# Performance work log

Hardware: AMD Instinct MI355X
Metric: run time of the kernel (lower is better)

The kernel has to match this reference:

```python
"""Hybrid decoder block: parallel retention + chunked spatial-gating branches with a Griffin-style sigmoid-gated merge, plus Gemma-3n-style per-layer input embeddings.

Inputs:
  x           (BATCH, SEQ, D_MODEL)              residual stream
  p           (DEPTH, BATCH, SEQ, PLE_DIM)       per-layer input embeddings
  w_in        (DEPTH, D_MODEL, IN_WIDTH)         single combined input projection
  w_ret_out   (DEPTH, RET_WIDTH, D_MODEL)        retention branch -> D_MODEL
  w_sgu_out   (DEPTH, SGU_WIDTH, D_MODEL)        spatial-gating branch -> D_MODEL
  w_out       (DEPTH, D_MODEL, D_MODEL)          shared output projection
  sgu_ws      (DEPTH, SGU_GROUPS, CHUNK, CHUNK)  per-group position-mixing matrices (causally masked)
  sgu_bs      (DEPTH, SGU_GROUPS, CHUNK)         per-group per-position spatial bias
  w_ple_gate  (DEPTH, D_MODEL, D_MODEL)          per-layer-embedding gate from residual
  w_ple_proj  (DEPTH, PLE_DIM, D_MODEL)          per-layer-embedding projection
  g_mixer     (DEPTH, D_MODEL)                   pre-mixer RMSNorm gain
  g_ple       (DEPTH, D_MODEL)                   RMSNorm gain for the embedding gate input
  g_final     (D_MODEL,)                         final RMSNorm gain
Output: (BATCH, SEQ, D_MODEL)
"""
import jax, jax.numpy as jnp
from jax import lax
import numpy as np

D_MODEL = 1024
BATCH = 16
SEQ = 4096
DEPTH = 1

PLE_DIM = 256
CHUNK = 128
RET_HEADS = 4
RET_V_DIM = D_MODEL // RET_HEADS
RET_QK_DIM = RET_V_DIM // 2
RET_WIDTH = RET_HEADS * RET_V_DIM
SGU_GROUPS = 4
SGU_WIDTH = D_MODEL
SGU_GROUP_DIM = SGU_WIDTH // SGU_GROUPS
ROPE_BASE = 10000.0
NORM_EPS = 1e-6
GN_EPS = 1e-5
IN_SPLITS = (RET_HEADS * RET_QK_DIM, RET_HEADS * RET_QK_DIM, RET_WIDTH, RET_WIDTH,
             SGU_WIDTH, SGU_WIDTH, SGU_WIDTH, D_MODEL, D_MODEL)
IN_WIDTH = sum(IN_SPLITS)


def rms_norm(x, g):
    xf = x.astype(jnp.float32)
    y = xf * lax.rsqrt(jnp.mean(xf * xf, axis=-1, keepdims=True) + NORM_EPS)
    return (y * g.astype(jnp.float32)).astype(x.dtype)


def unit_norm(x, eps):
    xf = x.astype(jnp.float32)
    mu = jnp.mean(xf, axis=-1, keepdims=True)
    var = jnp.mean(jnp.square(xf - mu), axis=-1, keepdims=True)
    return ((xf - mu) * lax.rsqrt(var + eps)).astype(x.dtype)


def rotary(x):
    s, d = x.shape[1], x.shape[-1]
    half = d // 2
    inv = ROPE_BASE ** (-jnp.arange(half, dtype=jnp.float32) / half)
    ang = jnp.arange(s, dtype=jnp.float32)[:, None] * inv[None, :]
    cos = jnp.cos(ang)[None, :, None, :].astype(x.dtype)
    sin = jnp.sin(ang)[None, :, None, :].astype(x.dtype)
    x1, x2 = x[..., :half], x[..., half:]
    return jnp.concatenate([x1 * cos - x2 * sin, x2 * cos + x1 * sin], axis=-1)


def retention(q, k, v):
    '''Chunkwise-recurrent multi-scale retention. q,k: (B,S,H,dk), v: (B,S,H,dv) -> (B,S,H,dv).'''
    b, s, h, dk = q.shape
    dv = v.shape[-1]
    n = s // CHUNK
    log_g = jnp.log(1.0 - 2.0 ** (-5.0 - jnp.arange(h, dtype=jnp.float32)))
    idx = jnp.arange(CHUNK, dtype=jnp.float32)
    diff = idx[:, None] - idx[None, :]
    decay_in = jnp.where(diff[None] >= 0,
                         jnp.exp(jnp.maximum(diff, 0.0)[None] * log_g[:, None, None]),
                         0.0).astype(q.dtype)
    zeta = jnp.exp((CHUNK - 1.0 - idx)[:, None] * log_g[None, :]).astype(q.dtype)
    xi = jnp.exp((idx + 1.0)[:, None] * log_g[None, :]).astype(q.dtype)
    chunk_decay = jnp.exp(CHUNK * log_g).astype(v.dtype)

    qc = (q * (dk ** -0.5)).reshape(b, n, CHUNK, h, dk)
    kc = k.reshape(b, n, CHUNK, h, dk)
    vc = v.reshape(b, n, CHUNK, h, dv)

    scores = jnp.einsum('bnihd,bnjhd->bnhij', qc, kc) * decay_in
    inner = jnp.einsum('bnhij,bnjhe->bnihe', scores, vc)

    kv = jnp.einsum('bnjhd,bnjhe->nbhde', kc * zeta[:, :, None], vc)

    def step(state, kv_n):
        return kv_n + chunk_decay[None, :, None, None] * state, state

    _, prev = lax.scan(step, jnp.zeros_like(kv[0]), kv)
    cross = jnp.einsum('bnihd,nbhde->bnihe', qc * xi[:, :, None], prev)
    return (inner + cross).reshape(b, s, h, dv)


def spatial_gating(u, v, ws, bs):
    '''Chunked causal gMLP spatial gating: u * (W_s v + b) within 128-position chunks.
    u, v: (B,S,SGU_WIDTH); ws: (G,C,C); bs: (G,C).'''
    b, s, _ = u.shape
    n = s // CHUNK
    v = unit_norm(v, GN_EPS).reshape(b, n, CHUNK, SGU_GROUPS, SGU_GROUP_DIM)
    ws_causal = ws * jnp.tril(jnp.ones((CHUNK, CHUNK), ws.dtype))[None]
    mixed = jnp.einsum('gij,bnjgd->bnigd', ws_causal, v) + bs.T[None, None, :, :, None]
    return u * mixed.reshape(b, s, SGU_WIDTH)


def setup_inputs(seed: int = 0) -> dict:
    key = jax.random.key(seed)
    ks = jax.random.split(key, 13)
    f32 = jnp.float32
    nrm = lambda k, shape, scale: jax.random.normal(k, shape, f32) * scale
    return {
        'x': jax.random.normal(ks[0], (BATCH, SEQ, D_MODEL), f32),
        'p': jax.random.normal(ks[1], (DEPTH, BATCH, SEQ, PLE_DIM), f32),
        'w_in': nrm(ks[2], (DEPTH, D_MODEL, IN_WIDTH), D_MODEL ** -0.5),
        'w_ret_out': nrm(ks[3], (DEPTH, RET_WIDTH, D_MODEL), RET_WIDTH ** -0.5),
        'w_sgu_out': nrm(ks[4], (DEPTH, SGU_WIDTH, D_MODEL), SGU_WIDTH ** -0.5),
        'w_out': nrm(ks[5], (DEPTH, D_MODEL, D_MODEL), D_MODEL ** -0.5),
        'sgu_ws': nrm(ks[6], (DEPTH, SGU_GROUPS, CHUNK, CHUNK), CHUNK ** -0.5),
        'sgu_bs': 1.0 + nrm(ks[7], (DEPTH, SGU_GROUPS, CHUNK), 0.01),
        'w_ple_gate': nrm(ks[8], (DEPTH, D_MODEL, D_MODEL), D_MODEL ** -0.5),
        'w_ple_proj': nrm(ks[9], (DEPTH, PLE_DIM, D_MODEL), PLE_DIM ** -0.5),
        'g_mixer': 1.0 + nrm(ks[10], (DEPTH, D_MODEL), 0.05),
        'g_ple': 1.0 + nrm(ks[11], (DEPTH, D_MODEL), 0.05),
        'g_final': 1.0 + nrm(ks[12], (D_MODEL,), 0.05),
    }


def reference(x, p, w_in, w_ret_out, w_sgu_out, w_out, sgu_ws, sgu_bs,
              w_ple_gate, w_ple_proj, g_mixer, g_ple, g_final):
    b, s, _ = x.shape
    split_at = np.cumsum(IN_SPLITS)[:-1].tolist()
    for i in range(DEPTH):
        h = rms_norm(x, g_mixer[i])
        proj = jnp.einsum('bsd,de->bse', h, w_in[i])
        q, k, v, ret_gate, su, sv, sgu_gate, merge_ret, merge_sgu = jnp.split(proj, split_at, axis=-1)

        q = rotary(q.reshape(b, s, RET_HEADS, RET_QK_DIM))
        k = rotary(k.reshape(b, s, RET_HEADS, RET_QK_DIM))
        ret = retention(q, k, v.reshape(b, s, RET_HEADS, RET_V_DIM))
        ret = unit_norm(ret, GN_EPS).reshape(b, s, RET_WIDTH) * jax.nn.silu(ret_gate)

        sgu = spatial_gating(jax.nn.gelu(su, approximate=False), jax.nn.gelu(sv, approximate=False),
                             sgu_ws[i], sgu_bs[i]) * jax.nn.silu(sgu_gate)

        merged = (jax.nn.sigmoid(merge_ret) * jnp.einsum('bse,ed->bsd', ret, w_ret_out[i])
                  + jax.nn.sigmoid(merge_sgu) * jnp.einsum('bse,ed->bsd', sgu, w_sgu_out[i]))
        x = x + jnp.einsum('bsd,de->bse', merged, w_out[i])

        ple_gate = jax.nn.sigmoid(jnp.einsum('bsd,de->bse', rms_norm(x, g_ple[i]), w_ple_gate[i]))
        x = x + ple_gate * jnp.einsum('bsp,pd->bsd', p[i], w_ple_proj[i])
    return rms_norm(x, g_final)
```

## Files before the change

kernel.hip:

```cpp
#include <hip/hip_runtime.h>
#include <hip/hip_cooperative_groups.h>
#include <cstdio>
namespace cg = cooperative_groups;

#define LAS __attribute__((address_space(3)))
typedef unsigned short bf16_t;
typedef short bf16x8 __attribute__((ext_vector_type(8)));
typedef float f32x4 __attribute__((ext_vector_type(4)));
typedef float f32x2 __attribute__((ext_vector_type(2)));
typedef unsigned u32x4 __attribute__((ext_vector_type(4)));
typedef unsigned u32x2 __attribute__((ext_vector_type(2)));

constexpr int T_ALL = 65536, DM = 1024, NSL = 2, TS = T_ALL / NSL, BSL = 16 / NSL;
constexpr int NTHR = 512;
constexpr int LDS_STAGE = 131072, LDS_BYTES = LDS_STAGE + 16;
constexpr size_t MiB = 1ull << 20;
constexpr size_t UB = (size_t)TS * 1024 * 2;
constexpr size_t WS_WIN = 0, WS_WR = 16 * MiB, WS_WS = 18 * MiB, WS_WO = 20 * MiB, WS_WG = 22 * MiB, WS_WPP = 24 * MiB, WS_WC = 24 * MiB + 512 * 1024,
                 WS_COS = 25 * MiB, WS_SIN = 26 * MiB, WS_RSQ1 = 27 * MiB, WS_RSQ2 = 27 * MiB + 256 * 1024, WS_BAR = 28 * MiB,
                 WS_H = 32 * MiB, WS_PB = 160 * MiB, WS_SL = 192 * MiB;
constexpr size_t WS_QK = WS_SL, WS_V = WS_SL + UB, WS_SV = WS_SL + 2 * UB, WS_RG2 = WS_SL + 3 * UB, WS_UG2 = WS_SL + 5 * UB, WS_MR2 = WS_SL + 7 * UB, WS_MS2 = WS_SL + 9 * UB,
                 WS_PP = WS_SL + 11 * UB, WS_END = WS_SL + 13 * UB;
static_assert(WS_END == 1024 * MiB, "workspace map");

// ... 112 lines not shown
            PG8_WAIT_V(6); PG8_BAR; PG8_MMA(1, 1, At, B1); PG8_BAR;
            PG8_LDB(B0, 1, 0); PG8_SCHED; PG8_LDA(At, 1, 0); PG8_STAGE(PG8_SA(0, 1), a2 + hstep, voffA);
            PG8_WAIT_L(8); PG8_BAR; PG8_WAIT_L(0); PG8_MMA(0, 0, At, B0); PG8_BAR; PG8_SCHED;
            PG8_LDB(B1, 1, 1); PG8_STAGE(PG8_SB(1, 0), b3, voffB);
            PG8_BAR; PG8_WAIT_L(0); PG8_MMA(0, 1, At, B1); PG8_BAR;
            PG8_LDA(At, 1, 1); PG8_STAGE(PG8_SA(1, 0), a3, voffA);
            PG8_BAR; PG8_WAIT_L(0); PG8_MMA(1, 0, At, B0); PG8_BAR; PG8_SCHED;
            PG8_STAGE(PG8_SB(1, 1), b3 + hstep, voffB);
            PG8_WAIT_V(6); PG8_BAR; PG8_MMA(1, 1, At, B1); PG8_BAR;
        }
        {
            int epm = cur.pm, epn = cur.pn, efr = fr, efq = fq; asm volatile("" : "+s"(epm), "+s"(epn), "+v"(efr), "+v"(efq));
            const Unit eu{epm, epn, cur.part};
            E(acc, eu, wr, wc, efr, efq);
        }
        if (!has_next) break;
        if (!E.keep(cur)) {
#pragma unroll
            for (int a = 0; a < 2; ++a)
#pragma unroll
                for (int b = 0; b < 2; ++b)
#pragma unroll
                    for (int m = 0; m < 4; ++m)
#pragma unroll
                        for (int n = 0; n < 2; ++n) acc[a][b][m][n] = (f32x4){0.f, 0.f, 0.f, 0.f};
        }
        cur = nxt; cA = nA; cB = nB; ++ui;
    }
    PG8_WAIT_V(0);
    if (wr == 0) PG8_BAR;
    PG8_BAR;
#undef PG8_SA
#undef PG8_SB
#undef PG8_STAGE
#undef PG8_LDA
#undef PG8_LDB
#undef PG8_MMA
#undef PG8_WAIT_V
#undef PG8_WAIT_L
#undef PG8_BAR
#undef PG8_SCHED
}
}
using pg8::Unit;
typedef f32x4 AccT[2][2][4][2];

__device__ __forceinline__ u32x4 pack8(f32x4 a, f32x4 b) { u32x4 w; w.x = cvt_pk_bf16(a[0], a[1]); w.y = cvt_pk_bf16(a[2], a[3]); w.z = cvt_pk_bf16(b[0], b[1]); w.w = cvt_pk_bf16(b[2], b[3]); return w; }
__device__ __forceinline__ u32x2 pack4(f32x4 a) { u32x2 w; w.x = cvt_pk_bf16(a[0], a[1]); w.y = cvt_pk_bf16(a[2], a[3]); return w; }
__device__ __forceinline__ void unpack8(u32x4 w, f32x4& a, f32x4& b) { a = (f32x4){bf_lo(w.x), bf_hi(w.x), bf_lo(w.y), bf_hi(w.y)}; b = (f32x4){bf_lo(w.z), bf_hi(w.z), bf_lo(w.w), bf_hi(w.w)}; }
__device__ __forceinline__ f32x4 unpack4(u32x2 w) { return (f32x4){bf_lo(w.x), bf_hi(w.x), bf_lo(w.y), bf_hi(w.y)}; }

struct Epi1 {
    static constexpr bool PERM = true;
    bf16_t *QK, *UG; const float* cs; const float* sn; int sl; float* svs;
    __device__ __forceinline__ bool keep(const Unit&) const { return false; }
    __device__ __forceinline__ void operator()(AccT& acc, const Unit& u, int wr, int wc, int fr, int fq) const {
        const int pn = u.pn, cl = wc * 32 + 8 * fq, row0 = u.pm * 256 + wr * 64 + fr;
        if (pn < 4) {
            const int isk = pn >> 1, t = pn & 1, head = 2 * t + (cl >> 6), dim0 = cl & 63;
            const float sc = isk ? 1.0f : 0.08838834764831845f;
            bf16_t* base = QK + isk * 512 + head * 128 + dim0;
            f32x4 tb[2][2][4];
#define ROT_LD(b, buf) do { _Pragma("unroll") for (int mm = 0; mm < 2; ++mm) { const int pos_ = (row0 + ((b) >> 1) * 128 + (((b) & 1) * 2 + mm) * 16) & 4095; \
                tb[buf][mm][0] = *(const f32x4*)(cs + pos_ * 64 + dim0); tb[buf][mm][1] = *(const f32x4*)(cs + pos_ * 64 + dim0 + 4); \
                tb[buf][mm][2] = *(const f32x4*)(sn + pos_ * 64 + dim0); tb[buf][mm][3] = *(const f32x4*)(sn + pos_ * 64 + dim0 + 4); } } while (0)
            ROT_LD(0, 0);
#pragma unroll
            for (int b = 0; b < 4; ++b) {
                if (b + 1 < 4) ROT_LD(b + 1, (b + 1) & 1);
#pragma unroll
                for (int mm = 0; mm < 2; ++mm) {
                    const int ai = b >> 1, m = (b & 1) * 2 + mm, row = row0 + ai * 128 + m * 16;
                    const f32x4 c0 = tb[b & 1][mm][0], c1 = tb[b & 1][mm][1], s0 = tb[b & 1][mm][2], s1 = tb[b & 1][mm][3];
                    const f32x4 x1a = acc[ai][0][m][0], x1b = acc[ai][0][m][1], x2a = acc[ai][1][m][0], x2b = acc[ai][1][m][1];
                    const f32x4 o1a = (x1a * c0 - x2a * s0) * sc, o1b = (x1b * c1 - x2b * s1) * sc, o2a = (x2a * c0 + x1a * s0) * sc, o2b = (x2b * c1 + x1b * s1) * sc;
                    *(u32x4*)(base + (size_t)row * 1024) = pack8(o1a, o1b);
                    *(u32x4*)(base + (size_t)row * 1024 + 64) = pack8(o2a, o2b);
                }
            }
#undef ROT_LD
        } else if (pn >= 12 && pn < 20) {
            bf16_t* base = UG + 128 * (pn - 12) + cl;
#pragma unroll
            for (int ai = 0; ai < 2; ++ai)
#pragma unroll
                for (int m = 0; m < 4; ++m) {
                    const int row = row0 + ai * 128 + m * 16;
                    const f32x4 ua = gelu4(acc[ai][0][m][0]), ub = gelu4(acc[ai][0][m][1]);
                    const f32x4 ga = acc[ai][1][m][0], gb = acc[ai][1][m][1];
                    *(u32x4*)(base + (size_t)row * 1024) = pack8(ua * ga * sig4(ga), ub * gb * sig4(gb));
                }
        } else if (pn < 8) {
            bf16_t* vt = QK + (size_t)TS * 1024;
#pragma unroll
            for (int ai = 0; ai < 2; ++ai)
#pragma unroll
                for (int m = 0; m < 4; ++m) {
                    const int e = ai * 128 + wr * 64 + m * 16 + fr;
#pragma unroll
                    for (int bj = 0; bj < 2; ++bj)
                        *(u32x4*)(vt + (((size_t)(u.pm * 2 + bj) * 4 + (pn - 4)) * 256 + e) * 128 + cl) = pack8(acc[ai][bj][m][0], acc[ai][bj][m][1]);
                }
        } else {
            const int act = pn < 8 ? 0 : pn < 12 ? 1 : pn < 24 ? 2 : 3;
            const int bidx = pn < 8 ? 1 : pn < 12 ? 3 + sl : pn < 24 ? 2 : pn < 28 ? 7 + sl : 9 + sl;
            const int tl = pn < 8 ? pn - 4 : pn < 12 ? pn - 8 : pn < 24 ? pn - 20 : pn < 28 ? pn - 24 : pn - 28;
            bf16_t* base = QK + (size_t)bidx * ((size_t)TS * 1024) + tl * 256 + cl;
#pragma unroll
            for (int ai = 0; ai < 2; ++ai)
#pragma unroll
                for (int m = 0; m < 4; ++m) {
                    const int row = row0 + ai * 128 + m * 16; float ssum = 0.f, ssq = 0.f;
#pragma unroll
                    for (int bj = 0; bj < 2; ++bj) {
                        f32x4 a = acc[ai][bj][m][0], b = acc[ai][bj][m][1];
                        if (act == 1) { a = a * sig4(a); b = b * sig4(b); }
                        else if (act == 2) { a = gelu4(a); b = gelu4(b);
                            ssum += ((a[0] + a[1]) + (a[2] + a[3])) + ((b[0] + b[1]) + (b[2] + b[3]));
                            ssq += ((a[0] * a[0] + a[1] * a[1]) + (a[2] * a[2] + a[3] * a[3])) + ((b[0] * b[0] + b[1] * b[1]) + (b[2] * b[2] + b[3] * b[3])); }
                        else if (act == 3) { a = sig4(a); b = sig4(b); }
                        *(u32x4*)(base + (size_t)row * 1024 + bj * 128) = pack8(a, b);
                    }
                    if (act == 2) {
                        ssum += __shfl_xor(ssum, 16); ssum += __shfl_xor(ssum, 32); ssq += __shfl_xor(ssq, 16); ssq += __shfl_xor(ssq, 32);
                        if (fq == 0) *(f32x2*)(svs + (size_t)row * 32 + tl * 8 + wc * 2) = (f32x2){ssum, ssq};
                    }
                }
        }
    }
};
struct Epi6 {
    static constexpr bool PERM = true;
    const bf16_t* MR; const bf16_t* MS; bf16_t* O;
    __device__ __forceinline__ bool keep(const Unit& u) const { return u.part == 0; }
    __device__ __forceinline__ void operator()(AccT& acc, const Unit& u, int wr, int wc, int fr, int fq) const {
        const int row0 = u.pm * 256 + wr * 64 + fr, col0 = u.pn * 256 + wc * 32 + 8 * fq;
        u32x4 sb[4][2], rb[4][2];
#define E6_LD(g) do { _Pragma("unroll") for (int bj = 0; bj < 2; ++bj) { const size_t off_ = (size_t)(row0 + ((g) >> 2) * 128 + ((g) & 3) * 16) * 1024 + col0 + bj * 128; \
            sb[(g) & 3][bj] = *(const u32x4*)(MS + off_); if (u.part == 0) rb[(g) & 3][bj] = *(const u32x4*)(MR + off_); } } while (0)
        E6_LD(0); E6_LD(1); E6_LD(2);
#pragma unroll
        for (int g = 0; g < 8; ++g) {
            if (g + 3 < 8) E6_LD(g + 3);
            const int ai = g >> 2, m = g & 3;
#pragma unroll
            for (int bj = 0; bj < 2; ++bj) {
                const size_t off = (size_t)(row0 + ai * 128 + m * 16) * 1024 + col0 + bj * 128;
                f32x4 sa, sbv; unpack8(sb[g & 3][bj], sa, sbv);
                if (u.part == 0) {
                    f32x4 ra, rbv; unpack8(rb[g & 3][bj], ra, rbv);
#pragma unroll
                    for (int j = 0; j < 4; ++j) { acc[ai][bj][m][0][j] *= ra[j] * __builtin_amdgcn_rcpf(fmaxf(sa[j], 1e-30f)); acc[ai][bj][m][1][j] *= rbv[j] * __builtin_amdgcn_rcpf(fmaxf(sbv[j], 1e-30f)); }
                } else {
                    *(u32x4*)(O + off) = pack8(acc[ai][bj][m][0] * sa, acc[ai][bj][m][1] * sbv);
                }
            }
        }
#undef E6_LD
    }
};
struct EpiStore {
    static constexpr bool PERM = true;
    bf16_t* O;
    __device__ __forceinline__ bool keep(const Unit&) const { return false; }
    __device__ __forceinline__ void operator()(AccT& acc, const Unit& u, int wr, int wc, int fr, int fq) const {
        const int row0 = u.pm * 256 + wr * 64 + fr, col0 = u.pn * 256 + wc * 32 + 8 * fq;
#pragma unroll
        for (int ai = 0; ai < 2; ++ai)
#pragma unroll
            for (int m = 0; m < 4; ++m)
#pragma unroll
                for (int bj = 0; bj < 2; ++bj)
                    *(u32x4*)(O + (size_t)(row0 + ai * 128 + m * 16) * 1024 + col0 + bj * 128) = pack8(acc[ai][bj][m][0], acc[ai][bj][m][1]);
    }
};
struct Epi7 {
    static constexpr bool PERM = false;
    const float* x; bf16_t* X1B; float* rsq; int tok0;
    __device__ __forceinline__ bool keep(const Unit&) const { return false; }
    __device__ __forceinline__ void operator()(AccT& acc, const Unit& u, int wr, int wc, int fr, int fq) const {
        const int row0 = u.pm * 256 + wr * 64 + fr, col0 = u.pn * 256 + wc * 32 + 4 * fq;
        f32x4 xb[4][2][2];
#define E7_LD(g) do { _Pragma("unroll") for (int bj = 0; bj < 2; ++bj) _Pragma("unroll") for (int n = 0; n < 2; ++n) \
            xb[(g) & 3][bj][n] = *(const f32x4*)(x + ((size_t)tok0 + row0 + ((g) >> 2) * 128 + ((g) & 3) * 16) * 1024 + col0 + bj * 128 + n * 16); } while (0)
        E7_LD(0); E7_LD(1); E7_LD(2);
#pragma unroll
        for (int g = 0; g < 8; ++g) {
            if (g + 3 < 8) E7_LD(g + 3);
            const int ai = g >> 2, m = g & 3, row = row0 + ai * 128 + m * 16; const size_t tok = (size_t)tok0 + row; float ss = 0.f;
#pragma unroll
            for (int bj = 0; bj < 2; ++bj)
#pragma unroll
                for (int n = 0; n < 2; ++n) {
                    const int col = col0 + bj * 128 + n * 16;
                    const f32x4 o = xb[g & 3][bj][n] + acc[ai][bj][m][n];
                    *(u32x2*)(X1B + (size_t)row * 1024 + col) = pack4(o);
                    ss += (o[0] * o[0] + o[1] * o[1]) + (o[2] * o[2] + o[3] * o[3]);
                }
            ss += __shfl_xor(ss, 16); ss += __shfl_xor(ss, 32);
            if (fq == 0) rsq[tok * 16 + u.pn * 4 + wc] = ss;
        }
#undef E7_LD
    }
};
struct Epi8 {
    static constexpr bool PERM = false;
    const bf16_t* X1B; bf16_t* X2B; const bf16_t* PP; const float* rsq1; float* rsq2; int tok0;
    __device__ __forceinline__ bool keep(const Unit&) const { return false; }
    __device__ __forceinline__ void operator()(AccT& acc, const Unit& u, int wr, int wc, int fr, int fq) const {
        const int row0 = u.pm * 256 + wr * 64 + fr, col0 = u.pn * 256 + wc * 32 + 4 * fq;
        float rs[8];
        {   f32x4 sl[8];
#pragma unroll
            for (int r = 0; r < 8; ++r) sl[r] = *(const f32x4*)(rsq1 + ((size_t)tok0 + row0 + (r >> 2) * 128 + (r & 3) * 16) * 16 + 4 * fq);
#pragma unroll
            for (int r = 0; r < 8; ++r) { float t = (sl[r][0] + sl[r][1]) + (sl[r][2] + sl[r][3]); t += __shfl_xor(t, 16); t += __shfl_xor(t, 32); rs[r] = t; } }
        u32x2 pb[4][2][2], xb[4][2][2];
#define E8_LD(g) do { _Pragma("unroll") for (int bj = 0; bj < 2; ++bj) _Pragma("unroll") for (int n = 0; n < 2; ++n) { \
            const size_t off_ = (size_t)(row0 + ((g) >> 2) * 128 + ((g) & 3) * 16) * 1024 + col0 + bj * 128 + n * 16; \
            pb[(g) & 3][bj][n] = *(const u32x2*)(PP + off_); xb[(g) & 3][bj][n] = *(const u32x2*)(X1B + off_); } } while (0)
        E8_LD(0); E8_LD(1); E8_LD(2);
#pragma unroll
        for (int g = 0; g < 8; ++g) {
            if (g + 3 < 8) E8_LD(g + 3);
            const int ai = g >> 2, m = g & 3, row = row0 + ai * 128 + m * 16; const size_t tok = (size_t)tok0 + row; float ss = 0.f;
            const float rstd = rsqrtf(rs[g] * (1.0f / 1024.0f) + 1e-6f);
#pragma unroll
            for (int bj = 0; bj < 2; ++bj)
#pragma unroll
                for (int n = 0; n < 2; ++n) {
                    const size_t off = (size_t)row * 1024 + col0 + bj * 128 + n * 16;
                    const f32x4 gt = sig4(acc[ai][bj][m][n] * rstd);
                    const f32x4 o = unpack4(xb[g & 3][bj][n]) + gt * unpack4(pb[g & 3][bj][n]);
                    *(u32x2*)(X2B + off) = pack4(o);
                    ss += (o[0] * o[0] + o[1] * o[1]) + (o[2] * o[2] + o[3] * o[3]);
                }
            ss += __shfl_xor(ss, 16); ss += __shfl_xor(ss, 32);
            if (fq == 0) rsq2[tok * 16 + u.pn * 4 + wc] = ss;
        }
#undef E8_LD
    }
};

__device__ __forceinline__ int srccol_win(int np) {
    const int pn = np >> 8, L = np & 255;
    if (pn < 4) { const int isk = pn >> 1, t = pn & 1, half = L >> 7, i = L & 127, head = 2 * t + (i >> 6), dim = (i & 63) + 64 * half; return isk * 512 + head * 128 + dim; }
    if (pn < 8) return 1024 + (pn - 4) * 256 + L;
    if (pn < 12) return 2048 + (pn - 8) * 256 + L;
    if (pn < 20) { const int t = pn - 12; return L < 128 ? 3072 + 128 * t + L : 5120 + 128 * t + (L - 128); }
    if (pn < 24) return 4096 + (pn - 20) * 256 + L;
    if (pn < 28) return 6144 + (pn - 24) * 256 + L;
    return 7168 + (pn - 28) * 256 + L;
}
__device__ __forceinline__ void p0_transpose(LAS float* tile, const float* src, int ldsrc, int k0, int c0, bf16_t* dst, int ldk, int n0, const float* kscale, int tid) {
#pragma unroll
    for (int p = 0; p < 2; ++p) {
        const int r = (tid >> 4) + 32 * p, c4 = (tid & 15) * 4;
        const f32x4 v = *(const f32x4*)(src + (size_t)(k0 + r) * ldsrc + c0 + c4);
        const float s = kscale ? kscale[k0 + r] : 1.0f;
        tile[r * 65 + c4 + 0] = v[0] * s; tile[r * 65 + c4 + 1] = v[1] * s; tile[r * 65 + c4 + 2] = v[2] * s; tile[r * 65 + c4 + 3] = v[3] * s;
    }
    __syncthreads();
    {
        const int n = tid >> 3, kc = (tid & 7) * 8;
        u32x4 w;
        w.x = cvt_pk_bf16(tile[(kc + 0) * 65 + n], tile[(kc + 1) * 65 + n]); w.y = cvt_pk_bf16(tile[(kc + 2) * 65 + n], tile[(kc + 3) * 65 + n]);
        w.z = cvt_pk_bf16(tile[(kc + 4) * 65 + n], tile[(kc + 5) * 65 + n]); w.w = cvt_pk_bf16(tile[(kc + 6) * 65 + n], tile[(kc + 7) * 65 + n]);
        *(u32x4*)(dst + (size_t)(n0 + n) * ldk + k0 + kc) = w;
    }
    __syncthreads();
}

struct Params { const float *x, *p, *w_in, *w_ret, *w_sgu, *w_out, *sws, *sbs, *wpg, *wpp, *gm, *gp, *gf; float* out; unsigned char* ws; };

__device__ __forceinline__ void phase0(const Params& P, LAS unsigned char* lds, int tid, int wid, int lane) {
    unsigned char* ws = P.ws;
    const int G = gridDim.x, bx = blockIdx.x;
    LAS float* tile = (LAS float*)lds;
    for (int idx = bx; idx < 3136; idx += G) {
        if (idx < 2048) { const int kt = idx & 15, ntl = idx >> 4; p0_transpose(tile, P.w_in, 8192, kt * 64, srccol_win(ntl * 64), (bf16_t*)(ws + WS_WIN), 1024, ntl * 64, nullptr, tid); }
        else if (idx < 3072) { const int w = (idx - 2048) >> 8, r = (idx - 2048) & 255, kt = r & 15, ntl = r >> 4;
            const float* src = w == 0 ? P.w_ret : w == 1 ? P.w_sgu : w == 2 ? P.w_out : P.wpg;
            bf16_t* dst = (bf16_t*)(ws + (w == 0 ? WS_WR : w == 1 ? WS_WS : w == 2 ? WS_WO : WS_WG));
            p0_transpose(tile, src, 1024, kt * 64, ntl * 64, dst, 1024, ntl * 64, w == 3 ? P.gp : nullptr, tid); }
        else { const int r = idx - 3072, kt = r & 3, ntl = r >> 2; p0_transpose(tile, P.wpp, 1024, kt * 64, ntl * 64, (bf16_t*)(ws + WS_WPP), 256, ntl * 64, nullptr, tid); }
    }
    const int gt = bx * NTHR + tid, gn = G * NTHR;
    for (int i = gt; i < 4 * 128 * 128; i += gn) { const int r = (i >> 7) & 127, c = i & 127; const float v = c <= r ? P.sws[i] : 0.0f; ((bf16_t*)(ws + WS_WC))[i] = (bf16_t)(cvt_pk_bf16(v, 0.f) & 0xffffu); }
    for (int i = gt; i < 4096 * 64; i += gn) {
        const int pos = i >> 6, j = i & 63;
        const float inv = exp2f(-(float)j * (13.287712379549449f / 64.0f));
        const float ang = (float)pos * inv;
        const double a = (double)ang; const double nrev = rint(a * 0.15915494309189535); const float r = (float)(a - nrev * 6.283185307179586);
        ((float*)(ws + WS_COS))[i] = cosf(r); ((float*)(ws + WS_SIN))[i] = sinf(r);
    }
    for (size_t i = (size_t)gt * 8; i < (size_t)T_ALL * 256; i += (size_t)gn * 8) {
        const f32x4 a = *(const f32x4*)(P.p + i), b = *(const f32x4*)(P.p + i + 4);
        *(u32x4*)((bf16_t*)(ws + WS_PB) + i) = pack8(a, b);
    }
    {
        f32x4 gv[4];
#pragma unroll
        for (int i = 0; i < 4; ++i) gv[i] = *(const f32x4*)(P.gm + lane * 4 + 256 * i);
        for (int row = bx * 8 + wid; row < T_ALL; row += G * 8) {
            const float* xr = P.x + (size_t)row * 1024; f32x4 v[4]; float ss = 0.f;
// ... 111 lines not shown
    f32x4 acc[16];
    const int i = 16 * wid + fr; const float xi = fexp(lg * (float)(i + 1));
#pragma unroll
    for (int eb = 0; eb < 16; ++eb) {
        f32x4 a = (f32x4){0.f, 0.f, 0.f, 0.f};
#pragma unroll
        for (int ks = 0; ks < 4; ++ks) { const bf16x8 pf = *(const LAS bf16x8*)(sP + (16 * eb + fr) * 272 + (32 * ks + 8 * fq) * 2); a = __builtin_amdgcn_mfma_f32_16x16x32_bf16(pf, qf[ks], a, 0, 0, 0); }
        acc[eb] = a * xi;
    }
    bf16x8 pfr[4];
#pragma unroll
    for (int ks = 0; ks < 4; ++ks) {
        float pv[8];
#pragma unroll
        for (int hf = 0; hf < 2; ++hf)
#pragma unroll
            for (int r = 0; r < 4; ++r) { const int jb = 2 * ks + hf, j = 16 * jb + 4 * fq + r; pv[4 * hf + r] = (j <= i) ? sacc[jb][r] * fexp(lg * (float)(i - j)) : 0.0f; }
        u32x4 w; w.x = cvt_pk_bf16(pv[0], pv[1]); w.y = cvt_pk_bf16(pv[2], pv[3]); w.z = cvt_pk_bf16(pv[4], pv[5]); w.w = cvt_pk_bf16(pv[6], pv[7]);
        pfr[ks] = __builtin_bit_cast(bf16x8, w);
    }
    __syncthreads();
    asm volatile("" : "+v"(tid));
    tile_store_b128(tv, lds, 272, tid);
    __syncthreads();
#pragma unroll
    for (int ks = 0; ks < 4; ++ks) {
        if (2 * ks <= wid) {
#pragma unroll
            for (int eb = 0; eb < 16; ++eb) {
                const LAS unsigned char* p = lds + (16 * eb + fr) * 272 + (32 * ks + 4 * fq) * 2;
                const u32x2 lo = *(const LAS u32x2*)p, hi = *(const LAS u32x2*)(p + 32);
                const u32x4 w = (u32x4){lo.x, lo.y, hi.x, hi.y};
                acc[eb] = __builtin_amdgcn_mfma_f32_16x16x32_bf16(__builtin_bit_cast(bf16x8, w), pfr[ks], acc[eb], 0, 0, 0);
            }
        }
    }
    float s = 0.f;
#pragma unroll
    for (int eb = 0; eb < 16; ++eb) s += (acc[eb][0] + acc[eb][1]) + (acc[eb][2] + acc[eb][3]);
    s += __shfl_xor(s, 16); s += __shfl_xor(s, 32);
    const float mu = s * (1.0f / 256.0f); float q = 0.f;
#pragma unroll
    for (int eb = 0; eb < 16; ++eb) { const f32x4 d = acc[eb] - mu; q += (d[0] * d[0] + d[1] * d[1]) + (d[2] * d[2] + d[3] * d[3]); }
    q += __shfl_xor(q, 16); q += __shfl_xor(q, 32);
    const float rstd = rsqrtf(q * (1.0f / 256.0f) + 1e-5f);
    const bf16_t* rgrow = RG + (tok0 + i) * 1024 + h * 256 + 4 * fq; bf16_t* rorow = RO + (tok0 + i) * 1024 + h * 256 + 4 * fq;
    u32x2 gl[16];
#pragma unroll
    for (int eb = 0; eb < 16; ++eb) gl[eb] = *(const u32x2*)(rgrow + 16 * eb);
#pragma unroll
    for (int eb = 0; eb < 16; ++eb) *(u32x2*)(rorow + 16 * eb) = pack4((acc[eb] - mu) * rstd * unpack4(gl[eb]));
}

__device__ __forceinline__ void p5_unit(LAS unsigned char* lds, const bf16_t* SV, const float* SVS, bf16_t* UO, const bf16_t* WC, const float* bias, int chunk, int tid, int wid, int lane) {
    const int fr = lane & 15, fq = lane >> 4; const size_t tok0 = (size_t)chunk * 128;
    LAS unsigned char* sW = lds; LAS unsigned char* sV = lds + 34816; LAS float* st = (LAS float*)(lds + 34816 + 66048);
    __syncthreads();
    {
        const int r = 16 * wid + (lane >> 2);
        const float* sp = SVS + (tok0 + r) * 32 + (lane & 3) * 8;
        const f32x4 p0 = *(const f32x4*)sp, p1 = *(const f32x4*)(sp + 4);
        float sm = (p0[0] + p0[2]) + (p1[0] + p1[2]), sq = (p0[1] + p0[3]) + (p1[1] + p1[3]);
        sm += __shfl_xor(sm, 1); sm += __shfl_xor(sm, 2); sq += __shfl_xor(sq, 1); sq += __shfl_xor(sq, 2);
        const float mu = sm * (1.0f / 1024.0f), var = fmaxf(sq * (1.0f / 1024.0f) - mu * mu, 0.0f);
        if ((lane & 3) == 0) { st[2 * r] = mu; st[2 * r + 1] = rsqrtf(var + 1e-5f); }
    }
    TileRegs<128, 128> tw; TileRegs<128, 256> tv;
    { int tg = tid; asm volatile("" : "+v"(tg)); tile_load(tw, WC, 128, tg); tile_load(tv, SV + tok0 * 1024, 1024, tg); }
    for (int g = 0; g < 4; ++g) {
        __syncthreads();
        tile_store_b128(tw, sW, 272, tid);
#pragma unroll
        for (int i = 0; i < 8; ++i) {
            const int c = tid + i * NTHR, r = c >> 5, ch = c & 31;
            f32x4 a, b; unpack8(tv.v[i], a, b);
            const float mu = st[2 * r], rs = st[2 * r + 1];
            const u32x4 w = pack8((a - mu) * rs, (b - mu) * rs);
            LAS unsigned* d = (LAS unsigned*)(sV + r * 516 + ch * 16); d[0] = w.x; d[1] = w.y; d[2] = w.z; d[3] = w.w;
        }
        __syncthreads();
        int tg = tid; asm volatile("" : "+v"(tg));
        if (g < 3) { tile_load(tw, WC + (g + 1) * 16384, 128, tg); tile_load(tv, SV + tok0 * 1024 + (g + 1) * 256, 1024, tg); }
        u32x2 ul[8][2]; float bvl[8];
        {   const int lfr = tg & 15, lfq = (tg & 63) >> 4;
#pragma unroll
            for (int ib = 0; ib < 8; ++ib) { bvl[ib] = bias[g * 128 + 16 * ib + lfr];
#pragma unroll
                for (int c2 = 0; c2 < 2; ++c2) ul[ib][c2] = *(const u32x2*)(UO + (tok0 + 16 * ib + lfr) * 1024 + g * 256 + 16 * (2 * wid + c2) + 4 * lfq); } }
        f32x4 acc[8][2];
#pragma unroll
        for (int a = 0; a < 8; ++a)
#pragma unroll
            for (int b = 0; b < 2; ++b) acc[a][b] = (f32x4){0.f, 0.f, 0.f, 0.f};
#pragma unroll
        for (int ks = 0; ks < 4; ++ks) {
            bf16x8 vf[2];
#pragma unroll
            for (int c2 = 0; c2 < 2; ++c2) { unsigned short o[8]; gather8(sV, 516, 32 * ks + 8 * fq, 16 * (2 * wid + c2) + fr, o); vf[c2] = mk8(o); }
#pragma unroll
            for (int ib = 0; ib < 8; ++ib) {
                if (ib >= 2 * ks) {
                    const bf16x8 wf = *(const LAS bf16x8*)(sW + (16 * ib + fr) * 272 + (32 * ks + 8 * fq) * 2);
#pragma unroll
                    for (int c2 = 0; c2 < 2; ++c2) acc[ib][c2] = __builtin_amdgcn_mfma_f32_16x16x32_bf16(vf[c2], wf, acc[ib][c2], 0, 0, 0);
                }
            }
        }
#pragma unroll
        for (int ib = 0; ib < 8; ++ib)
#pragma unroll
            for (int c2 = 0; c2 < 2; ++c2)
                *(u32x2*)(UO + (tok0 + 16 * ib + fr) * 1024 + g * 256 + 16 * (2 * wid + c2) + 4 * fq) = pack4((acc[ib][c2] + bvl[ib]) * unpack4(ul[ib][c2]));
    }
}

#define XB_TMO      128
#define XB_XCNT(j)  (256  + 64 * (j))
#define XB_XSUB(j)  (1280 + 64 * (j))
// ... 39 lines not shown
        if (old + 1u == (gen + 1u) * nloc) {
            __builtin_amdgcn_fence(__ATOMIC_RELEASE, "agent");
            asm volatile("s_waitcnt vmcnt(0)" ::: "memory");
            const unsigned og = xb_add(&bar[XB_TOP], 1u);
            const unsigned tg = og / nx;
            if (og + 1u == (tg + 1u) * nx) xb_add(&bar[XB_TOPGEN], 1u);
            else XB_SPIN(xb_ld(&bar[XB_TOPGEN]) == tg, bar);
            __builtin_amdgcn_fence(__ATOMIC_ACQUIRE, "agent");
            xb_add(&bar[XB_XGEN(b.x)], 1u);
            asm volatile("s_waitcnt vmcnt(0)" ::: "memory");
        } else {
            XB_SPIN(xb_ld(&bar[XB_XGEN(b.x)]) == gen, bar);
            __builtin_amdgcn_fence(__ATOMIC_ACQUIRE, "agent");
            asm volatile("s_waitcnt vmcnt(0)" ::: "memory");
        }
    }
    __syncthreads();
}

#if defined(EXPM) && (EXPM & 64)
#define GSYNC() do { xcd_barrier(xbar); xcd_barrier(xbar); } while (0)
#else
#define GSYNC() xcd_barrier(xbar)
#endif
#define FRESH_IDS int tid_ = threadIdx.x; asm volatile("" : "+v"(tid_)); const int tid = tid_, wid = __builtin_amdgcn_readfirstlane(tid >> 6), lane = tid & 63; (void)wid; (void)lane;
__global__ void __launch_bounds__(NTHR, 2) mega(Params P) {
    extern __shared__ __attribute__((aligned(16))) unsigned char lds_raw[];
    LAS unsigned char* lds = (LAS unsigned char*)lds_raw;
    cg::grid_group grid = cg::this_grid();
    const int G = gridDim.x, bx = blockIdx.x;
    unsigned char* ws = P.ws;
    bf16_t* const WIN = (bf16_t*)(ws + WS_WIN); bf16_t* const WR = (bf16_t*)(ws + WS_WR); bf16_t* const WSG = (bf16_t*)(ws + WS_WS); bf16_t* const WO = (bf16_t*)(ws + WS_WO);
    bf16_t* const WG = (bf16_t*)(ws + WS_WG); bf16_t* const WPP = (bf16_t*)(ws + WS_WPP); bf16_t* const WC = (bf16_t*)(ws + WS_WC);
    float* const RSQ1 = (float*)(ws + WS_SV); float* const RSQ2 = (float*)(ws + WS_SV + 8 * MiB);
    bf16_t* const H = (bf16_t*)(ws + WS_H); bf16_t* const PB = (bf16_t*)(ws + WS_PB);
    bf16_t* const QK = (bf16_t*)(ws + WS_QK); bf16_t* const V = (bf16_t*)(ws + WS_V); bf16_t* const SV = (bf16_t*)(ws + WS_SV);
    bf16_t* const RG2 = (bf16_t*)(ws + WS_RG2); bf16_t* const UG2 = (bf16_t*)(ws + WS_UG2); bf16_t* const MR2 = (bf16_t*)(ws + WS_MR2); bf16_t* const MS2 = (bf16_t*)(ws + WS_MS2);
    bf16_t* const PREV = (bf16_t*)P.out;
    bf16_t* const MERGED = H; bf16_t* const X1B = QK; bf16_t* const PP = (bf16_t*)(ws + WS_PP);
    volatile LAS unsigned* xst = (volatile LAS unsigned*)(lds + LDS_STAGE);
    if (threadIdx.x < 4) xst[threadIdx.x] = 0u;
    __syncthreads();
    const XcdBarrier xbar = xcd_barrier_post((unsigned*)(ws + WS_BAR), xst);

    { FRESH_IDS phase0(P, lds, tid, wid, lane); }
    if (P.ws == nullptr) grid.sync();

    for (int sl = 0; sl < NSL; ++sl) {
        const int tokb = sl * TS;
        bf16_t* const RG = RG2 + (size_t)tokb * 1024; bf16_t* const UG = UG2 + (size_t)tokb * 1024;
        GSYNC();
        {
            pg8::Src1V g{H + (size_t)tokb * 1024, WIN, 1024}; pg8::StaticOrder S; S.init(TS, 8192, G, bx);
            Epi1 E{QK, UG, (const float*)(ws + WS_COS), (const float*)(ws + WS_SIN), sl, (float*)((unsigned char*)P.out + 64 * MiB)};
            pg8::gemm_phase(lds, g, 1024, S, E);
        }
        GSYNC();
        { FRESH_IDS for (int u = bx; u < BSL * 32 * 4; u += G) p2_unit(lds, QK, V, PREV, u, tid, wid, lane); }
        { FRESH_IDS for (int c = bx; c < BSL * 32; c += G) p5_unit(lds, SV, (const float*)((unsigned char*)P.out + 64 * MiB), UG, WC, P.sbs, c, tid, wid, lane); }
        GSYNC();
        { FRESH_IDS
        for (int it = bx * NTHR + tid; it < BSL * 4 * 256 * 32; it += G * NTHR) {
            const int d4 = it & 31, e = (it >> 5) & 255, h = (it >> 13) & 3, bl = it >> 15;
            const float cd = fexp(128.0f * lgam(h));
            f32x4 run = (f32x4){0.f, 0.f, 0.f, 0.f};
            const size_t base = ((size_t)(bl * 32) * 4 + h) * 32768 + e * 128 + d4 * 4;
#pragma unroll 8
            for (int n = 0; n < 32; ++n) {
                const size_t o = base + (size_t)n * 4 * 32768;
                const f32x4 kv = unpack4(*(const u32x2*)(PREV + o));
                *(u32x2*)(PREV + o) = pack4(run);
                run = kv + run * cd;
            }
        } }
        GSYNC();
        { FRESH_IDS for (int u = bx; u < BSL * 32 * 4; u += G) p4_unit(lds, QK, V, PREV, RG, RG, u, tid, wid, lane); }
    }
    GSYNC();
    {
        pg8::Src2 g{RG2, WR, (long)((const char*)UG2 - (const char*)RG2), (long)((const char*)WSG - (const char*)WR), 1024}; pg8::DualOrder S; S.init(T_ALL, 1024, G, bx);
        Epi6 E{MR2, MS2, MERGED};
        pg8::gemm_phase(lds, g, 1024, S, E);
    }
    GSYNC();
    {
        pg8::Src1 g{MERGED, WO, 1024}; pg8::StaticOrder S; S.init(T_ALL, 1024, G, bx);
        Epi7 E{P.x, X1B, RSQ1, 0};
        pg8::gemm_phase(lds, g, 1024, S, E);
        pg8::Src1 g2{PB, WPP, 256};
        EpiStore E2{PP};
        pg8::gemm_phase(lds, g2, 256, S, E2);
    }
    GSYNC();
    {
        pg8::Src1 g{X1B, WG, 1024}; pg8::StaticOrder S; S.init(T_ALL, 1024, G, bx);
        Epi8 E{X1B, MERGED, PP, RSQ1, RSQ2, 0};
        pg8::gemm_phase(lds, g, 1024, S, E);
    }
    GSYNC();
    {
        FRESH_IDS
        f32x4 gv[4];
#pragma unroll
        for (int i = 0; i < 2; ++i) { gv[2 * i] = *(const f32x4*)(P.gf + lane * 8 + 512 * i); gv[2 * i + 1] = *(const f32x4*)(P.gf + lane * 8 + 512 * i + 4); }
        for (int row = bx * 8 + wid; row < T_ALL; row += G * 8) {
            float sq = RSQ2[(size_t)row * 16 + (lane & 15)]; sq += __shfl_xor(sq, 1); sq += __shfl_xor(sq, 2); sq += __shfl_xor(sq, 4); sq += __shfl_xor(sq, 8);
            const float rstd = rsqrtf(sq * (1.0f / 1024.0f) + 1e-6f); float* o = P.out + (size_t)row * 1024; const bf16_t* xr = MERGED + (size_t)row * 1024;
#pragma unroll
            for (int i = 0; i < 2; ++i) { f32x4 a, b; unpack8(*(const u32x4*)(xr + lane * 8 + 512 * i), a, b);
                *(f32x4*)(o + lane * 8 + 512 * i) = a * rstd * gv[2 * i]; *(f32x4*)(o + lane * 8 + 512 * i + 4) = b * rstd * gv[2 * i + 1]; }
        }
    }
// ... 24 lines not shown
```

Before: 2.536 ms.

## Precompute merge gate ratio in projection epilogue and recompute SGU norm stats in spatial unit

The merge_ret and merge_sgu projection columns are now interleaved so a single epilogue tile sees both. It writes sig(mr)*(1+exp(-ms)) and sig(ms) directly, so the output-projection epilogue loads one gate tensor per part and drops the reciprocal. The GELU row-statistics side buffer (partial sums and sums of squares written by the input-GEMM epilogue) is removed. The spatial-gating unit instead recomputes per-row mean and variance by re-reading the bf16 SV rows. This trades extra reads in p5 for less epilogue work, fewer loads in the output-projection epilogue, and no scratch traffic, and it slightly changes numerics because stats now come from bf16-rounded values.

```diff
diff --git a/kernel.hip b/kernel.hip
--- a/kernel.hip
+++ b/kernel.hip
@@ -188,7 +188,7 @@
 
 struct Epi1 {
     static constexpr bool PERM = true;
-    bf16_t *QK, *UG; const float* cs; const float* sn; int sl; float* svs;
+    bf16_t *QK, *UG; const float* cs; const float* sn; int sl;
     __device__ __forceinline__ bool keep(const Unit&) const { return false; }
     __device__ __forceinline__ void operator()(AccT& acc, const Unit& u, int wr, int wc, int fr, int fq) const {
         const int pn = u.pn, cl = wc * 32 + 8 * fq, row0 = u.pm * 256 + wr * 64 + fr;
@@ -226,6 +226,27 @@
                     const f32x4 ga = acc[ai][1][m][0], gb = acc[ai][1][m][1];
                     *(u32x4*)(base + (size_t)row * 1024) = pack8(ua * ga * sig4(ga), ub * gb * sig4(gb));
                 }
+        } else if (pn >= 24) {
+            bf16_t* rbase = QK + (size_t)(3 + 2 * NSL + sl) * ((size_t)TS * 1024) + 128 * (pn - 24) + cl;
+            bf16_t* sbase = QK + (size_t)(3 + 3 * NSL + sl) * ((size_t)TS * 1024) + 128 * (pn - 24) + cl;
+#pragma unroll
+            for (int ai = 0; ai < 2; ++ai)
+#pragma unroll
+                for (int m = 0; m < 4; ++m) {
+                    const int row = row0 + ai * 128 + m * 16;
+                    f32x4 r[2], sg[2];
+#pragma unroll
+                    for (int n = 0; n < 2; ++n) {
+                        const f32x4 b = acc[ai][1][m][n];
+                        const f32x4 one = (f32x4){1.0f + __builtin_amdgcn_exp2f(-1.4426950408889634f * b[0]), 1.0f + __builtin_amdgcn_exp2f(-1.4426950408889634f * b[1]),
+                                                  1.0f + __builtin_amdgcn_exp2f(-1.4426950408889634f * b[2]), 1.0f + __builtin_amdgcn_exp2f(-1.4426950408889634f * b[3])};
+                        sg[n] = (f32x4){__builtin_amdgcn_rcpf(one[0]), __builtin_amdgcn_rcpf(one[1]), __builtin_amdgcn_rcpf(one[2]), __builtin_amdgcn_rcpf(one[3])};
+                        r[n] = sig4(acc[ai][0][m][n]) * one;
+                    }
+                    *(u32x4*)(rbase + (size_t)row * 1024) = pack8(r[0], r[1]);
+                    *(u32x4*)(sbase + (size_t)row * 1024) = pack8(sg[0], sg[1]);
+                    asm volatile("" ::: "memory");
+                }
         } else if (pn < 8) {
             bf16_t* vt = QK + (size_t)TS * 1024;
 #pragma unroll
@@ -246,20 +267,14 @@
             for (int ai = 0; ai < 2; ++ai)
 #pragma unroll
                 for (int m = 0; m < 4; ++m) {
-                    const int row = row0 + ai * 128 + m * 16; float ssum = 0.f, ssq = 0.f;
+                    const int row = row0 + ai * 128 + m * 16;
 #pragma unroll
                     for (int bj = 0; bj < 2; ++bj) {
                         f32x4 a = acc[ai][bj][m][0], b = acc[ai][bj][m][1];
                         if (act == 1) { a = a * sig4(a); b = b * sig4(b); }
-                        else if (act == 2) { a = gelu4(a); b = gelu4(b);
-                            ssum += ((a[0] + a[1]) + (a[2] + a[3])) + ((b[0] + b[1]) + (b[2] + b[3]));
-                            ssq += ((a[0] * a[0] + a[1] * a[1]) + (a[2] * a[2] + a[3] * a[3])) + ((b[0] * b[0] + b[1] * b[1]) + (b[2] * b[2] + b[3] * b[3])); }
+                        else if (act == 2) { a = gelu4(a); b = gelu4(b); }
                         else if (act == 3) { a = sig4(a); b = sig4(b); }
                         *(u32x4*)(base + (size_t)row * 1024 + bj * 128) = pack8(a, b);
-                    }
-                    if (act == 2) {
-                        ssum += __shfl_xor(ssum, 16); ssum += __shfl_xor(ssum, 32); ssq += __shfl_xor(ssq, 16); ssq += __shfl_xor(ssq, 32);
-                        if (fq == 0) *(f32x2*)(svs + (size_t)row * 32 + tl * 8 + wc * 2) = (f32x2){ssum, ssq};
                     }
                 }
         }
@@ -271,9 +286,9 @@
     __device__ __forceinline__ bool keep(const Unit& u) const { return u.part == 0; }
     __device__ __forceinline__ void operator()(AccT& acc, const Unit& u, int wr, int wc, int fr, int fq) const {
         const int row0 = u.pm * 256 + wr * 64 + fr, col0 = u.pn * 256 + wc * 32 + 8 * fq;
-        u32x4 sb[4][2], rb[4][2];
+        u32x4 sb[4][2];
 #define E6_LD(g) do { _Pragma("unroll") for (int bj = 0; bj < 2; ++bj) { const size_t off_ = (size_t)(row0 + ((g) >> 2) * 128 + ((g) & 3) * 16) * 1024 + col0 + bj * 128; \
-            sb[(g) & 3][bj] = *(const u32x4*)(MS + off_); if (u.part == 0) rb[(g) & 3][bj] = *(const u32x4*)(MR + off_); } } while (0)
+            if (u.part == 0) sb[(g) & 3][bj] = *(const u32x4*)(MR + off_); else sb[(g) & 3][bj] = *(const u32x4*)(MS + off_); } } while (0)
         E6_LD(0); E6_LD(1); E6_LD(2);
 #pragma unroll
         for (int g = 0; g < 8; ++g) {
@@ -284,9 +299,8 @@
                 const size_t off = (size_t)(row0 + ai * 128 + m * 16) * 1024 + col0 + bj * 128;
                 f32x4 sa, sbv; unpack8(sb[g & 3][bj], sa, sbv);
                 if (u.part == 0) {
-                    f32x4 ra, rbv; unpack8(rb[g & 3][bj], ra, rbv);
-#pragma unroll
-                    for (int j = 0; j < 4; ++j) { acc[ai][bj][m][0][j] *= ra[j] * __builtin_amdgcn_rcpf(fmaxf(sa[j], 1e-30f)); acc[ai][bj][m][1][j] *= rbv[j] * __builtin_amdgcn_rcpf(fmaxf(sbv[j], 1e-30f)); }
+#pragma unroll
+                    for (int j = 0; j < 4; ++j) { acc[ai][bj][m][0][j] *= sa[j]; acc[ai][bj][m][1][j] *= sbv[j]; }
                 } else {
                     *(u32x4*)(O + off) = pack8(acc[ai][bj][m][0] * sa, acc[ai][bj][m][1] * sbv);
                 }
@@ -385,8 +399,7 @@
     if (pn < 12) return 2048 + (pn - 8) * 256 + L;
     if (pn < 20) { const int t = pn - 12; return L < 128 ? 3072 + 128 * t + L : 5120 + 128 * t + (L - 128); }
     if (pn < 24) return 4096 + (pn - 20) * 256 + L;
-    if (pn < 28) return 6144 + (pn - 24) * 256 + L;
-    return 7168 + (pn - 28) * 256 + L;
+    { const int t = pn - 24; return L < 128 ? 6144 + 128 * t + L : 7168 + 128 * t + (L - 128); }
 }
 __device__ __forceinline__ void p0_transpose(LAS float* tile, const float* src, int ldsrc, int k0, int c0, bf16_t* dst, int ldk, int n0, const float* kscale, int tid) {
 #pragma unroll
@@ -604,18 +617,32 @@
     for (int eb = 0; eb < 16; ++eb) *(u32x2*)(rorow + 16 * eb) = pack4((acc[eb] - mu) * rstd * unpack4(gl[eb]));
 }
 
-__device__ __forceinline__ void p5_unit(LAS unsigned char* lds, const bf16_t* SV, const float* SVS, bf16_t* UO, const bf16_t* WC, const float* bias, int chunk, int tid, int wid, int lane) {
+__device__ __forceinline__ void p5_unit(LAS unsigned char* lds, const bf16_t* SV, const bf16_t* UG, bf16_t* UO, const bf16_t* WC, const float* bias, int chunk, int tid, int wid, int lane) {
     const int fr = lane & 15, fq = lane >> 4; const size_t tok0 = (size_t)chunk * 128;
     LAS unsigned char* sW = lds; LAS unsigned char* sV = lds + 34816; LAS float* st = (LAS float*)(lds + 34816 + 66048);
     __syncthreads();
-    {
-        const int r = 16 * wid + (lane >> 2);
-        const float* sp = SVS + (tok0 + r) * 32 + (lane & 3) * 8;
-        const f32x4 p0 = *(const f32x4*)sp, p1 = *(const f32x4*)(sp + 4);
-        float sm = (p0[0] + p0[2]) + (p1[0] + p1[2]), sq = (p0[1] + p0[3]) + (p1[1] + p1[3]);
-        sm += __shfl_xor(sm, 1); sm += __shfl_xor(sm, 2); sq += __shfl_xor(sq, 1); sq += __shfl_xor(sq, 2);
-        const float mu = sm * (1.0f / 1024.0f), var = fmaxf(sq * (1.0f / 1024.0f) - mu * mu, 0.0f);
-        if ((lane & 3) == 0) { st[2 * r] = mu; st[2 * r + 1] = rsqrtf(var + 1e-5f); }
+    for (int r4 = 0; r4 < 16; r4 += 4) {
+        u32x4 ra[4], rb[4];
+#pragma unroll
+        for (int k = 0; k < 4; ++k) { const bf16_t* row = SV + (tok0 + 16 * wid + r4 + k) * 1024; ra[k] = *(const u32x4*)(row + lane * 8); rb[k] = *(const u32x4*)(row + 512 + lane * 8); }
+        float sv4[4], qv4[4];
+#pragma unroll
+        for (int k = 0; k < 4; ++k) {
+            f32x4 a, b, c, d; unpack8(ra[k], a, b); unpack8(rb[k], c, d);
+            sv4[k] = ((a[0] + a[1]) + (a[2] + a[3])) + ((b[0] + b[1]) + (b[2] + b[3])) + ((c[0] + c[1]) + (c[2] + c[3])) + ((d[0] + d[1]) + (d[2] + d[3]));
+            qv4[k] = ((a[0] * a[0] + a[1] * a[1]) + (a[2] * a[2] + a[3] * a[3])) + ((b[0] * b[0] + b[1] * b[1]) + (b[2] * b[2] + b[3] * b[3]))
+                   + ((c[0] * c[0] + c[1] * c[1]) + (c[2] * c[2] + c[3] * c[3])) + ((d[0] * d[0] + d[1] * d[1]) + (d[2] * d[2] + d[3] * d[3]));
+        }
+#pragma unroll
+        for (int o = 32; o >= 1; o >>= 1) {
+#pragma unroll
+            for (int k = 0; k < 4; ++k) { sv4[k] += __shfl_xor(sv4[k], o); qv4[k] += __shfl_xor(qv4[k], o); }
+        }
+#pragma unroll
+        for (int k = 0; k < 4; ++k) {
+            const float mu = sv4[k] * (1.0f / 1024.0f), var = fmaxf(qv4[k] * (1.0f / 1024.0f) - mu * mu, 0.0f);
+            if (lane == 0) { st[2 * (16 * wid + r4 + k)] = mu; st[2 * (16 * wid + r4 + k) + 1] = rsqrtf(var + 1e-5f); }
+        }
     }
     TileRegs<128, 128> tw; TileRegs<128, 256> tv;
     { int tg = tid; asm volatile("" : "+v"(tg)); tile_load(tw, WC, 128, tg); tile_load(tv, SV + tok0 * 1024, 1024, tg); }
@@ -761,12 +788,12 @@
         GSYNC();
         {
             pg8::Src1V g{H + (size_t)tokb * 1024, WIN, 1024}; pg8::StaticOrder S; S.init(TS, 8192, G, bx);
-            Epi1 E{QK, UG, (const float*)(ws + WS_COS), (const float*)(ws + WS_SIN), sl, (float*)((unsigned char*)P.out + 64 * MiB)};
+            Epi1 E{QK, UG, (const float*)(ws + WS_COS), (const float*)(ws + WS_SIN), sl};
             pg8::gemm_phase(lds, g, 1024, S, E);
         }
         GSYNC();
         { FRESH_IDS for (int u = bx; u < BSL * 32 * 4; u += G) p2_unit(lds, QK, V, PREV, u, tid, wid, lane); }
-        { FRESH_IDS for (int c = bx; c < BSL * 32; c += G) p5_unit(lds, SV, (const float*)((unsigned char*)P.out + 64 * MiB), UG, WC, P.sbs, c, tid, wid, lane); }
+        { FRESH_IDS for (int c = bx; c < BSL * 32; c += G) p5_unit(lds, SV, UG, UG, WC, P.sbs, c, tid, wid, lane); }
         GSYNC();
         { FRESH_IDS
         for (int it = bx * NTHR + tid; it < BSL * 4 * 256 * 32; it += G * NTHR) {
```

Measured after the change: 2.507 ms. About the same (-1.1%).
